# Kernel tuning notes

Measured on AMD Instinct MI355X. Metric: run time of the kernel, lower is better.

Reference implementation:

```python
"""Hybrid bidirectional encoder trunk.

DEPTH layers, each a single pre-RMSNorm mixer sub-layer with two parallel branches:
  A: bidirectional chunked gated linear attention (GLA)
  B: bidirectional grouped-query attention with per-head QK RMSNorm and 2-D axial rotary positions
Both branches read the same normalised input through ONE combined input projection.
Each branch is SiLU-gated and projected to D_MODEL. The branches are then merged by
per-channel sigmoid gates computed from the input. One output projection and a residual
add follow. A final RMSNorm closes the trunk.

The same parameters are applied to two request groups:
  x_prompt (BATCH, SEQ, D_MODEL)        -> y_prompt (BATCH, SEQ, D_MODEL)
  x_sample (DEC_BATCH, DEC_SEQ, D_MODEL) -> y_sample (DEC_BATCH, DEC_SEQ, D_MODEL)
"""
import jax, jax.numpy as jnp
from jax import lax

D_MODEL = 1024
BATCH = 4
SEQ = 4096
DEPTH = 4
DEC_BATCH = 8
DEC_SEQ = 2048

GRID_W = 64
EPS = 1e-6
GLA_HEADS = 4
GLA_KEY_DIM = D_MODEL // 2
GLA_VALUE_DIM = D_MODEL
GLA_DK = GLA_KEY_DIM // GLA_HEADS
GLA_DV = GLA_VALUE_DIM // GLA_HEADS
GATE_RANK = 16
GATE_NORMALIZER = 16.0
GLA_CHUNK = 64
ATT_HEAD_DIM = 64
ATT_Q_HEADS = D_MODEL // ATT_HEAD_DIM
ATT_KV_HEADS = 4
ATT_GROUP = ATT_Q_HEADS // ATT_KV_HEADS
ATT_Q_DIM = ATT_Q_HEADS * ATT_HEAD_DIM
ATT_KV_DIM = ATT_KV_HEADS * ATT_HEAD_DIM
ROPE_AXIS_DIM = ATT_HEAD_DIM // 2
ROPE_THETA = 10000.0
Q_BLOCK = 128
IN_SIZES = (GLA_KEY_DIM, GLA_KEY_DIM, GLA_VALUE_DIM, GATE_RANK, GATE_RANK, GLA_VALUE_DIM,
            ATT_Q_DIM, ATT_KV_DIM, ATT_KV_DIM, ATT_Q_DIM, D_MODEL, D_MODEL)
IN_DIM = sum(IN_SIZES)


def rmsnorm(x, g):
    xf = x.astype(jnp.float32)
    y = xf * lax.rsqrt(jnp.mean(xf * xf, axis=-1, keepdims=True) + EPS)
    return (y * g.astype(jnp.float32)).astype(x.dtype)


def split_points():
    pts, acc = [], 0
    for s in IN_SIZES[:-1]:
        acc += s
        pts.append(acc)
    return pts


def gla_scan(q, k, v, g, strict):
    '''Chunked gated linear attention in one direction (increasing t).
    q, k, g: (B, H, T, dk) float32, with g the per-channel log decay (<= 0); v: (B, H, T, dv).
    o_i = sum_{j <= i} (q_i * exp(b_i - b_j)) . k_j v_j   (j < i if strict), where b = cumsum(g).'''
    B, H, T, dk = q.shape
    dv = v.shape[-1]
    n = T // GLA_CHUNK

    def to_chunks(a):
        return jnp.moveaxis(a.reshape(B, H, n, GLA_CHUNK, a.shape[-1]), 2, 0)

    idx = jnp.arange(GLA_CHUNK)
    mask = (idx[:, None] > idx[None, :]) if strict else (idx[:, None] >= idx[None, :])

    def step(S, inp):
        qi, ki, vi, gi = inp
        b = jnp.cumsum(gi, axis=2)
        diff = b[:, :, :, None, :] - b[:, :, None, :, :]
        decay = jnp.exp(jnp.where(mask[None, None, :, :, None], diff, -jnp.inf))
        A = jnp.einsum('bhic,bhjc,bhijc->bhij', qi, ki, decay)
        o = (jnp.einsum('bhij,bhjv->bhiv', A, vi)
             + jnp.einsum('bhic,bhcv->bhiv', qi * jnp.exp(b), S))
        b_last = b[:, :, -1:, :]
        S = (jnp.exp(b_last[:, :, 0, :])[..., None] * S
             + jnp.einsum('bhjc,bhjv->bhcv', ki * jnp.exp(b_last - b), vi))
        return S, o

    S0 = jnp.zeros((B, H, dk, dv), jnp.float32)
    _, o = lax.scan(step, S0, (to_chunks(q), to_chunks(k), to_chunks(v), to_chunks(g)))
    return jnp.moveaxis(o, 0, 2).reshape(B, H, T, dv)


def gla_branch(qa, ka, va, gfl, gbl, za, w_gate_f, b_gate_f, w_gate_b, b_gate_b,
               gla_norm_g, w_branch_a):
    B, T, _ = qa.shape

    def heads(a, d):
        return a.reshape(B, T, GLA_HEADS, d).transpose(0, 2, 1, 3).astype(jnp.float32)

    q = heads(qa, GLA_DK) * (GLA_DK ** -0.5)
    k = heads(ka, GLA_DK)
    v = heads(va, GLA_DV)
    gf = heads(jax.nn.log_sigmoid((gfl @ w_gate_f + b_gate_f).astype(jnp.float32)) / GATE_NORMALIZER, GLA_DK)
    gb = heads(jax.nn.log_sigmoid((gbl @ w_gate_b + b_gate_b).astype(jnp.float32)) / GATE_NORMALIZER, GLA_DK)
    flip = lambda a: jnp.flip(a, axis=2)
    o_f = gla_scan(q, k, v, gf, False)
    o_b = flip(gla_scan(flip(q), flip(k), flip(v), flip(gb), True))
    o = (o_f + o_b).transpose(0, 2, 1, 3)
    o = rmsnorm(o, gla_norm_g).reshape(B, T, GLA_VALUE_DIM).astype(za.dtype)
    return (o * jax.nn.silu(za)) @ w_branch_a


def axial_rope_angles(T):
    rows = T // GRID_W
    r = jnp.repeat(jnp.arange(rows, dtype=jnp.float32), GRID_W)
    c = jnp.tile(jnp.arange(GRID_W, dtype=jnp.float32), rows)
    nf = ROPE_AXIS_DIM // 2
    inv = ROPE_THETA ** (-jnp.arange(nf, dtype=jnp.float32) / nf)
    return r[:, None] * inv, c[:, None] * inv


def rotate(xs, ang):
    half = xs.shape[-1] // 2
    cos = jnp.cos(ang)[None, :, None, :]
    sin = jnp.sin(ang)[None, :, None, :]
    x1, x2 = xs[..., :half], xs[..., half:]
    return jnp.concatenate([x1 * cos - x2 * sin, x2 * cos + x1 * sin], axis=-1)


def apply_axial_rope(x, ang_r, ang_c):
    xf = x.astype(jnp.float32)
    out = jnp.concatenate([rotate(xf[..., :ROPE_AXIS_DIM], ang_r),
                           rotate(xf[..., ROPE_AXIS_DIM:], ang_c)], axis=-1)
    return out.astype(x.dtype)


def block_attention(q, k, v):
    '''Bidirectional GQA swept over 128-query blocks. q (B,T,Hq,dh), k/v (B,T,Hkv,dh).'''
    B, T, _, dh = q.shape
    nb = T // Q_BLOCK
    qb = jnp.moveaxis(q.reshape(B, nb, Q_BLOCK, ATT_KV_HEADS, ATT_GROUP, dh), 1, 0)
    scale = ATT_HEAD_DIM ** -0.5

    def one(qblk):
        s = jnp.einsum('bqkgd,bskd->bkgqs', qblk, k).astype(jnp.float32) * scale
        p = jax.nn.softmax(s, axis=-1)
        return jnp.einsum('bkgqs,bskd->bqkgd', p.astype(v.dtype), v)

    o = lax.map(one, qb)
    return jnp.moveaxis(o, 0, 1).reshape(B, T, ATT_Q_DIM)


def attn_branch(qb, kb, vb, zb, q_norm_g, k_norm_g, w_branch_b):
    B, T, _ = qb.shape
    q = rmsnorm(qb.reshape(B, T, ATT_Q_HEADS, ATT_HEAD_DIM), q_norm_g)
    k = rmsnorm(kb.reshape(B, T, ATT_KV_HEADS, ATT_HEAD_DIM), k_norm_g)
    v = vb.reshape(B, T, ATT_KV_HEADS, ATT_HEAD_DIM)
    ang_r, ang_c = axial_rope_angles(T)
    q = apply_axial_rope(q, ang_r, ang_c)
    k = apply_axial_rope(k, ang_r, ang_c)
    o = block_attention(q, k, v)
    return (o * jax.nn.silu(zb)) @ w_branch_b


def layer(x, norm_g, w_in, w_gate_f, b_gate_f, w_gate_b, b_gate_b, gla_norm_g,
          q_norm_g, k_norm_g, w_branch_a, w_branch_b, w_out):
    h = rmsnorm(x, norm_g)
    proj = h @ w_in
    qa, ka, va, gfl, gbl, za, qb, kb, vb, zb, ma, mb = jnp.split(proj, split_points(), axis=-1)
    ya = gla_branch(qa, ka, va, gfl, gbl, za, w_gate_f, b_gate_f, w_gate_b, b_gate_b,
                    gla_norm_g, w_branch_a)
    yb = attn_branch(qb, kb, vb, zb, q_norm_g, k_norm_g, w_branch_b)
    merged = jax.nn.sigmoid(ma) * ya + jax.nn.sigmoid(mb) * yb
    return x + merged @ w_out


def trunk(x, norm_g, w_in, w_gate_f, b_gate_f, w_gate_b, b_gate_b, gla_norm_g,
          q_norm_g, k_norm_g, w_branch_a, w_branch_b, w_out, final_norm_g):
    for l in range(DEPTH):
        x = layer(x, norm_g[l], w_in[l], w_gate_f[l], b_gate_f[l], w_gate_b[l], b_gate_b[l],
                  gla_norm_g[l], q_norm_g[l], k_norm_g[l], w_branch_a[l], w_branch_b[l], w_out[l])
    return rmsnorm(x, final_norm_g)


def setup_inputs(seed: int = 0) -> dict:
    key = jax.random.key(seed)
    ks = jax.random.split(key, 16)
    f32 = jnp.float32
    nrm = lambda k, shape, s: jax.random.normal(k, shape, f32) * s
    return {
        'x_prompt': nrm(ks[0], (BATCH, SEQ, D_MODEL), 1.0),
        'x_sample': nrm(ks[1], (DEC_BATCH, DEC_SEQ, D_MODEL), 1.0),
        'norm_g': 1.0 + nrm(ks[2], (DEPTH, D_MODEL), 0.02),
        'w_in': nrm(ks[3], (DEPTH, D_MODEL, IN_DIM), D_MODEL ** -0.5),
        'w_gate_f': nrm(ks[4], (DEPTH, GATE_RANK, GLA_KEY_DIM), GATE_RANK ** -0.5),
        'b_gate_f': nrm(ks[5], (DEPTH, GLA_KEY_DIM), 0.1),
        'w_gate_b': nrm(ks[6], (DEPTH, GATE_RANK, GLA_KEY_DIM), GATE_RANK ** -0.5),
        'b_gate_b': nrm(ks[7], (DEPTH, GLA_KEY_DIM), 0.1),
        'gla_norm_g': 1.0 + nrm(ks[8], (DEPTH, GLA_DV), 0.02),
        'q_norm_g': 1.0 + nrm(ks[9], (DEPTH, ATT_HEAD_DIM), 0.02),
        'k_norm_g': 1.0 + nrm(ks[10], (DEPTH, ATT_HEAD_DIM), 0.02),
        'w_branch_a': nrm(ks[11], (DEPTH, GLA_VALUE_DIM, D_MODEL), GLA_VALUE_DIM ** -0.5),
        'w_branch_b': nrm(ks[12], (DEPTH, ATT_Q_DIM, D_MODEL), ATT_Q_DIM ** -0.5),
        'w_out': nrm(ks[13], (DEPTH, D_MODEL, D_MODEL), D_MODEL ** -0.5),
        'final_norm_g': 1.0 + nrm(ks[14], (D_MODEL,), 0.02),
    }


def reference(x_prompt, x_sample, norm_g, w_in, w_gate_f, b_gate_f, w_gate_b, b_gate_b,
              gla_norm_g, q_norm_g, k_norm_g, w_branch_a, w_branch_b, w_out, final_norm_g):
    y_prompt = trunk(x_prompt, norm_g, w_in, w_gate_f, b_gate_f, w_gate_b, b_gate_b, gla_norm_g,
                     q_norm_g, k_norm_g, w_branch_a, w_branch_b, w_out, final_norm_g)
    y_sample = trunk(x_sample, norm_g, w_in, w_gate_f, b_gate_f, w_gate_b, b_gate_b, gla_norm_g,
                     q_norm_g, k_norm_g, w_branch_a, w_branch_b, w_out, final_norm_g)
    return (y_prompt, y_sample)
```

## Files before the change

### kernel.hip

```cpp
#include <hip/hip_runtime.h>
#include <hip/hip_cooperative_groups.h>
#include <hip/hip_bf16.h>
#include <cstdio>
#include <cstdint>
#include <cmath>
namespace cg = cooperative_groups;

#define LAS __attribute__((address_space(3)))
#define GAS __attribute__((address_space(1)))
typedef unsigned short bf16_t;
typedef short bf16x8 __attribute__((ext_vector_type(8)));
typedef float f32x4 __attribute__((ext_vector_type(4)));
typedef float f32x2 __attribute__((ext_vector_type(2)));
typedef float f32x16 __attribute__((ext_vector_type(16)));
typedef unsigned u32x4 __attribute__((ext_vector_type(4)));
typedef unsigned u32x2 __attribute__((ext_vector_type(2)));
typedef __bf16 bf16x2_t __attribute__((ext_vector_type(2)));

constexpr int DM = 1024, NTOK = 16384, DEPTH = 4, IN_DIM = 7712, LDP = 7936;
constexpr int C_QA = 0, C_KA = 512, C_VA = 1024, C_QB = 2048, C_KB = 3072, C_VB = 3328, C_ZA = 3584, C_ZB = 4608, C_MA = 5632, C_MB = 6656, C_GL = 7680;
constexpr float EPS = 1e-6f;
constexpr float C2 = 0.125f * 1.4426950408889634f;
constexpr float LN2 = 0.6931471805599453f, LOG2E = 1.4426950408889634f;

// ... 365 lines not shown
    VRD(1); SBAR(); GAPA(C0 = MFMA32(kf[2], qr[1], C0),   P0[10], P0[11], P0[12], P0[13], pw1[0] = PKW(P0, 8), pw1[1] = PKW(P0, 10), pw1); \
    VRD(5); SBAR(); GAPA(C1 = MFMA32(kf[3], qr[1], C1),   P0[14], P0[15], P1[0], P1[1],   pw1[2] = PKW(P0, 12), pw1[3] = PKW(P0, 14), pw1); \
    VRD(2); SBAR(); GAPA(C0 = MFMA32(kf[4], qr[2], C0),   P1[2], P1[3], P1[4], P1[5],     pw2[0] = PKW(P1, 0), pw2[1] = PKW(P1, 2), pw2); \
    VRD(6); SBAR(); GAPA(C1 = MFMA32(kf[5], qr[2], C1),   P1[6], P1[7], P1[8], P1[9],     pw2[2] = PKW(P1, 4), pw2[3] = PKW(P1, 6), pw2); \
    VRD(3); SBAR(); GAPA(C0 = MFMA32(kf[6], qr[3], C0),   P1[10], P1[11], P1[12], P1[13], pw3[0] = PKW(P1, 8), pw3[1] = PKW(P1, 10), pw3); \
    VRD(7); SBAR(); GAPA(C1 = MFMA32(kf[7], qr[3], C1),   P1[14], P1[15], 0.f, 0.f,       pw3[2] = PKW(P1, 12), pw3[3] = PKW(P1, 14), pw3); \
    l_reg += sacc; \
    if (GK) { DMA_K((t) + 3, sl_cur); } if (GV) { DMA_V((t) + 1, sl_next); } \
    { float a = MX3(C0[0], C0[1], C1[0]), b = MX3(C0[2], C0[3], C1[1]); a = MX3(a, C1[2], C1[3]); \
      _Pragma("unroll") for (int r = 4; r < 16; r += 4) { a = MX3(a, C0[r], C0[r + 1]); b = MX3(b, C0[r + 2], C0[r + 3]); a = MX3(a, C1[r], C1[r + 1]); b = MX3(b, C1[r + 2], C1[r + 3]); } \
      float rm = __builtin_fmaxf(a, b); { auto rr = __builtin_amdgcn_permlane32_swap(__float_as_uint(rm), __float_as_uint(rm), false, false); rm = __builtin_fmaxf(__uint_as_float(rr[0]), __uint_as_float(rr[1])); } \
      resc = false; \
      if (__builtin_expect(__any(rm > (float)THRL), 0)) { const float dl = __builtin_fmaxf(rm, 0.f); mhat += dl; \
        _Pragma("unroll") for (int r = 0; r < 16; ++r) { C0[r] -= dl; C1[r] -= dl; } \
        _Pragma("unroll") for (int r = 0; r < 16; ++r) negm[r] = -mhat; asm volatile("" : "+v"(negm)); \
        const float f = __builtin_amdgcn_exp2f(-dl); l_reg *= f; if (hi == 0) wsf[r32] = f; resc = true; } } \
    SBAR(); \
    GAPB(o[0] = MFMA32(PAF(0), VFR(0), o[0]), C0, 0); \
    GAPB(o[1] = MFMA32(PAF(0), VFR(4), o[1]), C0, 4); \
    KRD(GL, 0); GAPB(o[0] = MFMA32(PAF(1), VFR(1), o[0]), C0, 8); \
    KRD(GL, 1); GAPB(o[1] = MFMA32(PAF(1), VFR(5), o[1]), C0, 12); \
    KRD(GL, 2); GAPB(o[0] = MFMA32(PAF(2), VFR(2), o[0]), C1, 0); \
    KRD(GL, 3); GAPB(o[1] = MFMA32(PAF(2), VFR(6), o[1]), C1, 4); \
    GAPB(o[0] = MFMA32(PAF(3), VFR(3), o[0]), C1, 8); \
    GAPB(o[1] = MFMA32(PAF(3), VFR(7), o[1]), C1, 12); \
    } while (0)
  int t = 1;
  for (; t + 5 < NT; t += 2) {
    STEP(pB0, pB1, pA0, pA1, t, true, true, true);     WAIT_BAR(2); RESC(); ROT();
    STEP(pA0, pA1, pB0, pB1, t + 1, true, true, true); WAIT_BAR(2); RESC(); ROT();
  }
  #define ENDW(tt) do { if ((tt) + 3 < NT) { WAIT_BAR(2); } else if ((tt) + 2 < NT) { WAIT_BAR(1); } else { WAIT_BAR(0); } } while (0)
  for (; t + 1 < NT; t += 2) {
    STEP(pB0, pB1, pA0, pA1, t, (t + 3 < NT), (t + 1 < NT), (t + 1 < NT));       ENDW(t);     RESC(); ROT();
    STEP(pA0, pA1, pB0, pB1, t + 1, (t + 4 < NT), (t + 2 < NT), (t + 2 < NT));   ENDW(t + 1); RESC(); ROT();
  }
  STEP(pB0, pB1, pA0, pA1, NT - 1, false, false, false); RESC();
  { float sacc = pB0[0] + pB0[1]; _Pragma("unroll") for (int r = 2; r < 16; ++r) sacc += pB0[r]; _Pragma("unroll") for (int r = 0; r < 16; ++r) sacc += pB1[r]; l_reg += sacc;
    pw0 = (u32x4){PKW(pB0, 0), PKW(pB0, 2), PKW(pB0, 4), PKW(pB0, 6)}; pw1 = (u32x4){PKW(pB0, 8), PKW(pB0, 10), PKW(pB0, 12), PKW(pB0, 14)}; pw2 = (u32x4){PKW(pB1, 0), PKW(pB1, 2), PKW(pB1, 4), PKW(pB1, 6)}; pw3 = (u32x4){PKW(pB1, 8), PKW(pB1, 10), PKW(pB1, 12), PKW(pB1, 14)};
    SBAR(); pv(o, vb0 + sl_cur, PAF(0), PAF(1), PAF(2), PAF(3)); }
  #undef PKW
  #undef PAF
  #undef VFR
  #undef PIN
  #undef MX3
  #undef GAPA
  #undef GAPB
  #undef EX
  #undef VRD
  #undef KRD
  #undef STEP
  #undef ENDW
  { auto rr = __builtin_amdgcn_permlane32_swap(__float_as_uint(l_reg), __float_as_uint(l_reg), false, false); l_reg = __uint_as_float(rr[0]) + __uint_as_float(rr[1]); }
  if (hi == 0) wsf[32 + r32] = l_reg; asm volatile("s_waitcnt lgkmcnt(0)" ::: "memory");
  float rli[16];
  #pragma unroll
  for (int r = 0; r < 16; ++r) rli[r] = __builtin_amdgcn_rcpf(wsf[32 + crow(r, hi)]);
  bf16* Zw = Zu + (long)(wid * QBLK) * P;
  { bf16* stg = (bf16*)(shm + LDS_OST) + wid * 2048;
    #pragma unroll
    for (int r = 0; r < 16; ++r) { const int orow = crow(r, hi);
      #pragma unroll
      for (int d0 = 0; d0 < 2; ++d0) stg[orow * 64 + d0 * 32 + r32] = __float2bfloat16(o[d0][r] * rli[r]); }
    asm volatile("s_waitcnt lgkmcnt(0)" ::: "memory");
    #pragma unroll
    for (int i = 0; i < 4; ++i) { const int row = i * 8 + (lane >> 3), ch = lane & 7; const u32x4 v = *(const u32x4*)(stg + row * 64 + ch * 8);
      u32x4* zp = (u32x4*)(Zw + (long)row * P + ch * 8); const u32x4 z = *zp; u32x4 w;
      w.x = pk2(bflo(v.x) * silu(bflo(z.x)), bfhi(v.x) * silu(bfhi(z.x))); w.y = pk2(bflo(v.y) * silu(bflo(z.y)), bfhi(v.y) * silu(bfhi(z.y)));
      w.z = pk2(bflo(v.z) * silu(bflo(z.z)), bfhi(v.z) * silu(bfhi(z.z))); w.w = pk2(bflo(v.w) * silu(bflo(z.w)), bfhi(v.w) * silu(bfhi(z.w)));
      *zp = w; } }
  asm volatile("s_waitcnt vmcnt(0) lgkmcnt(0)\n\ts_barrier" ::: "memory");
  #undef DMA_K
  #undef DMA_V
  #undef START
  #undef RESC
  #undef ROT
}
#undef SBAR
#undef WAIT_BAR
}

#define XB_TMO      128
#define XB_XCNT(j)  (256  + 64 * (j))
#define XB_XSUB(j)  (1280 + 64 * (j))
#define XB_XGEN(j)  (2304 + 64 * (j))
#define XB_TOP      3328
#define XB_TOPGEN   3392
#define XCD_BAR_WORDS 3456
#define XB_SPIN_CAP (1u << 20)
__device__ __forceinline__ unsigned xb_ld(unsigned* p)              { return __hip_atomic_load(p, __ATOMIC_RELAXED, __HIP_MEMORY_SCOPE_AGENT); }
__device__ __forceinline__ unsigned xb_add(unsigned* p, unsigned v) { return __hip_atomic_fetch_add(p, v, __ATOMIC_RELAXED, __HIP_MEMORY_SCOPE_AGENT); }
__device__ __forceinline__ unsigned xb_xcc_id() { return (unsigned)__builtin_amdgcn_s_getreg((3 << 11) | 20) & 0xFu; }
#define XB_SPIN(cond, bar) do { unsigned _sp = 0; while (cond) { __builtin_amdgcn_s_sleep(1); \
    if ((++_sp & 255u) == 0u) { if (xb_ld(&(bar)[XB_TMO])) break; if (_sp > XB_SPIN_CAP) { atomicAdd(&(bar)[XB_TMO], 1u); break; } } } } while (0)
struct XcdBarrier { unsigned* bar; unsigned x; volatile LAS unsigned* st; };
__device__ __forceinline__ XcdBarrier xcd_barrier_post(unsigned* bar, volatile LAS unsigned* st) {
    XcdBarrier b; b.bar = bar; b.x = xb_xcc_id(); b.st = st;
    if (threadIdx.x == 0) (void)xb_add(&bar[XB_XCNT(b.x)], 1u);
    return b;
}
__device__ __forceinline__ void xcd_barrier_complete(unsigned* bar, unsigned x, unsigned& nloc, unsigned& nx) {
    const unsigned G = gridDim.x * gridDim.y * gridDim.z;
    unsigned sum, cnt, mine, sp = 0u;
    for (;;) {
        sum = 0u; cnt = 0u; mine = 0u;
#pragma unroll 1
        for (unsigned j = 0; j < 16; ++j) { const unsigned c = xb_ld(&bar[XB_XCNT(j)]); sum += c; cnt += (c > 0u) ? 1u : 0u; mine = (j == x) ? c : mine; }
        if (sum == G) break;
        __builtin_amdgcn_s_sleep(1);
        if ((++sp & 255u) == 0u) { if (xb_ld(&bar[XB_TMO])) break; if (sp > XB_SPIN_CAP) { atomicAdd(&bar[XB_TMO], 1u); break; } }
    }
    nloc = mine > 0u ? mine : 1u; nx = cnt > 0u ? cnt : 1u;
}
__device__ __forceinline__ void xcd_barrier(const XcdBarrier& b) {
    asm volatile("s_waitcnt vmcnt(0)" ::: "memory");
    __syncthreads();
    int t0 = threadIdx.x; asm volatile("" : "+v"(t0));
    if (t0 == 0) {
        unsigned* bar = b.bar;
        __builtin_amdgcn_s_waitcnt(0);
        unsigned nloc = b.st[0], nx = b.st[1];
        if (nloc == 0u) { xcd_barrier_complete(bar, b.x, nloc, nx); b.st[0] = nloc; b.st[1] = nx; }
        const unsigned old = xb_add(&bar[XB_XSUB(b.x)], 1u);
        const unsigned gen = old / nloc;
        if (old + 1u == (gen + 1u) * nloc) {
            __builtin_amdgcn_fence(__ATOMIC_RELEASE, "agent");
            asm volatile("s_waitcnt vmcnt(0)" ::: "memory");
            const unsigned og = xb_add(&bar[XB_TOP], 1u);
            const unsigned tg = og / nx;
            if (og + 1u == (tg + 1u) * nx) xb_add(&bar[XB_TOPGEN], 1u);
            else XB_SPIN(xb_ld(&bar[XB_TOPGEN]) == tg, bar);
            __builtin_amdgcn_fence(__ATOMIC_ACQUIRE, "agent");
            xb_add(&bar[XB_XGEN(b.x)], 1u);
            asm volatile("s_waitcnt vmcnt(0)" ::: "memory");
        } else {
            XB_SPIN(xb_ld(&bar[XB_XGEN(b.x)]) == gen, bar);
            __builtin_amdgcn_fence(__ATOMIC_ACQUIRE, "agent");
            asm volatile("s_waitcnt vmcnt(0)" ::: "memory");
        }
    }
    __syncthreads();
}

struct Args { const float* in[15]; float* out; unsigned char* ws; int ph_lo, ph_hi; };

__device__ __forceinline__ float wave_sum(float v) {
#pragma unroll
    for (int o = 1; o < 64; o <<= 1) v += __shfl_xor(v, o);
    return v;
}

__device__ __forceinline__ void tr_item(const float* W, int ldw, int k0, int n0, bf16_t* dst, int dpitch, const float* gk, float sc, LAS float* scr, int lane) {
#pragma unroll
    for (int i = 0; i < 32; ++i) { const int kk = 2 * i + (lane >> 5); float v = __builtin_nontemporal_load(W + (size_t)(k0 + kk) * ldw + n0 + (lane & 31)); if (gk) v *= gk[k0 + kk]; scr[kk * 33 + (lane & 31)] = v * sc; }
    asm volatile("s_waitcnt lgkmcnt(0)" ::: "memory");
    const int c = lane & 7;
#pragma unroll
    for (int j = 0; j < 4; ++j) { const int n = (lane >> 3) + 8 * j; const LAS float* s = scr + (8 * c) * 33 + n;
        u32x4 o; o.x = pk2(s[0 * 33], s[1 * 33]); o.y = pk2(s[2 * 33], s[3 * 33]); o.z = pk2(s[4 * 33], s[5 * 33]); o.w = pk2(s[6 * 33], s[7 * 33]);
        *(u32x4*)(dst + (size_t)n * dpitch + 8 * c) = o; }
    asm volatile("s_waitcnt lgkmcnt(0)" ::: "memory");
}
__device__ __forceinline__ int map_col(int n0) {
    if (n0 < 2048) return n0;
    if (n0 < 2080) return C_GL;
    if (n0 < 3104) return C_ZA + (n0 - 2080);
    if (n0 < 4128) return C_QB + (n0 - 3104);
    if (n0 < 4384) return C_KB + (n0 - 4128);
    if (n0 < 4640) return C_VB + (n0 - 4384);
    if (n0 < 5664) return C_ZB + (n0 - 4640);
    if (n0 < 6688) return C_MA + (n0 - 5664);
    return C_MB + (n0 - 6688);
}
constexpr int CV_IN = 16 * 241, CV_SQ = 16 * 32, CV_ITEMS = CV_IN + 3 * CV_SQ;
__device__ __forceinline__ void convert_item(const Args& args, int l, int r, bf16_t* WIN, bf16_t* WBR, bf16_t* WOUT, LAS float* scr, int lane) {
    if (r < CV_IN) { const int kb = r / 241, nb = r % 241, n0 = 32 * nb;
        tr_item(args.in[3] + (size_t)l * DM * IN_DIM, IN_DIM, 64 * kb, n0, WIN + (size_t)l * WIN_L + (size_t)map_col(n0) * DM + 64 * kb, DM, args.in[2] + l * DM, n0 < 512 ? 0.08838834764831845f : 1.f, scr, lane);
        return; }
    r -= CV_IN;
    const int which = r / CV_SQ; r %= CV_SQ; const int kb = r / 32, nb = r % 32;
    if (which == 0) tr_item(args.in[11] + (size_t)l * DM * DM, DM, 64 * kb, 32 * nb, WBR + (size_t)l * DM * 2048 + (size_t)(32 * nb) * 2048 + 64 * kb, 2048, nullptr, 1.f, scr, lane);
    else if (which == 1) tr_item(args.in[12] + (size_t)l * DM * DM, DM, 64 * kb, 32 * nb, WBR + (size_t)l * DM * 2048 + (size_t)(32 * nb) * 2048 + 1024 + 64 * kb, 2048, nullptr, 1.f, scr, lane);
    else tr_item(args.in[13] + (size_t)l * DM * DM, DM, 64 * kb, 32 * nb, WOUT + (size_t)l * DM * DM + (size_t)(32 * nb) * DM + 64 * kb, DM, nullptr, 1.f, scr, lane);
}

__device__ __forceinline__ void x_rows_to_bf16(const float* x, bf16_t* xb, float* ssp, int gw, int ngw, int lane) {
    for (int m = gw; m < NTOK; m += ngw) {
        const f32x4* xr = (const f32x4*)(x + (size_t)m * DM) + lane; f32x4 v[4]; float s = 0.f;
#pragma unroll
        for (int j = 0; j < 4; ++j) { v[j] = __builtin_nontemporal_load(xr + 64 * j); s += (v[j].x * v[j].x + v[j].y * v[j].y) + (v[j].z * v[j].z + v[j].w * v[j].w); }
        s = wave_sum(s);
        u32x2* o8 = (u32x2*)(xb + (size_t)m * DM) + lane;
#pragma unroll
        for (int j = 0; j < 4; ++j) { u32x2 w; w.x = pk2(v[j].x, v[j].y); w.y = pk2(v[j].z, v[j].w); o8[64 * j] = w; }
        if (lane < 16) ssp[(size_t)m * 16 + lane] = (lane == 0) ? s : 0.f;
    }
}

constexpr int PL_GL = 0, PL_TOT = 8192, PL_QF = 12288, PL_KF = PL_QF + 17408, PL_QB = PL_KF + 17408, PL_KB = PL_QB + 17408, PL_VT = PL_KB + 17408, PL_A = PL_VT + 36864, PL_END = PL_A + 9216;
static_assert(PL_END <= RING_BYTES, "prep LDS");
struct PrepIn { u32x2 gl; u32x4 v[4]; };
struct PrepW { float wf[16], wb[16], bf, bb; };
__device__ __forceinline__ void gla_prep_loadw(PrepW& w, const float* wgf, const float* bgf, const float* wgb, const float* bgb, int h) {
    int tid = threadIdx.x; asm volatile("" : "+v"(tid)); const int c = tid & 127;
#pragma unroll
    for (int r = 0; r < 16; ++r) { w.wf[r] = wgf[r * 512 + h * 128 + c]; w.wb[r] = wgb[r * 512 + h * 128 + c]; }
    w.bf = bgf[h * 128 + c]; w.bb = bgb[h * 128 + c];
}
__device__ __forceinline__ void gla_prep_load(PrepIn& in, const bf16_t* proj, int gc, int h) {
    int tid = threadIdx.x; asm volatile("" : "+v"(tid));
    const int row0 = gc * 64;
    { const int t = tid >> 3, r = (tid & 7) * 4; in.gl = *(const u32x2*)(proj + (size_t)(row0 + t) * LDP + C_GL + r); }
#pragma unroll
    for (int i = 0; i < 4; ++i) { const int idx = tid + 512 * i, t = idx & 63, dv = (idx >> 6) * 8; in.v[i] = *(const u32x4*)(proj + (size_t)(row0 + t) * LDP + C_VA + h * 256 + dv); }
}
__device__ __forceinline__ void gla_prep_tile(LAS unsigned char* lds, const PrepIn& in, const PrepW& pw, int gc, int h, bf16_t* proj,
                                              float* ef, float* eb, bf16_t* kltf, bf16_t* kltb, bf16_t* vtg, bf16_t* pst, int rmask) {
    int tid = threadIdx.x; asm volatile("" : "+v"(tid));
    const int lane = tid & 63, wave = tid >> 6, c = tid & 127, s = tid >> 7, l32 = lane & 31, hh = lane >> 5;
    const int row0 = gc * 64;
    LAS float* GLl = (LAS float*)(lds + PL_GL); LAS float* TOT = (LAS float*)(lds + PL_TOT);
    LAS bf16_t* QFl = (LAS bf16_t*)(lds + PL_QF); LAS bf16_t* KFl = (LAS bf16_t*)(lds + PL_KF); LAS bf16_t* QBl = (LAS bf16_t*)(lds + PL_QB); LAS bf16_t* KBl = (LAS bf16_t*)(lds + PL_KB);
    LAS bf16_t* VTl = (LAS bf16_t*)(lds + PL_VT); LAS bf16_t* Al = (LAS bf16_t*)(lds + PL_A);
    { const int t = tid >> 3, r = (tid & 7) * 4; const u32x2 g = in.gl;
      GLl[t * 32 + r] = bflo(g.x); GLl[t * 32 + r + 1] = bfhi(g.x); GLl[t * 32 + r + 2] = bflo(g.y); GLl[t * 32 + r + 3] = bfhi(g.y); }
#pragma unroll
    for (int i = 0; i < 4; ++i) { const int idx = tid + 512 * i, t = idx & 63, dv = (idx >> 6) * 8;
        const u32x4 v = in.v[i];
        VTl[(dv + 0) * 72 + t] = (bf16_t)(v.x & 0xffffu); VTl[(dv + 1) * 72 + t] = (bf16_t)(v.x >> 16);
        VTl[(dv + 2) * 72 + t] = (bf16_t)(v.y & 0xffffu); VTl[(dv + 3) * 72 + t] = (bf16_t)(v.y >> 16);
        VTl[(dv + 4) * 72 + t] = (bf16_t)(v.z & 0xffffu); VTl[(dv + 5) * 72 + t] = (bf16_t)(v.z >> 16);
        VTl[(dv + 6) * 72 + t] = (bf16_t)(v.w & 0xffffu); VTl[(dv + 7) * 72 + t] = (bf16_t)(v.w >> 16); }
    const float bfv = pw.bf, bbv = pw.bb;
    bf16_t qraw[16], kraw[16];
#pragma unroll
    for (int j = 0; j < 16; ++j) { qraw[j] = proj[(size_t)(row0 + 16 * s + j) * LDP + C_QA + h * 128 + c]; kraw[j] = proj[(size_t)(row0 + 16 * s + j) * LDP + C_KA + h * 128 + c]; }
    LDS_BARRIER();
    float pf[16], sb[16];
#pragma unroll
    for (int j = 0; j < 16; ++j) { const int t = 16 * s + j; float zf = bfv, zb = bbv;
#pragma unroll
        for (int r = 0; r < 16; r += 4) { const f32x4 ga = *(const LAS f32x4*)(GLl + t * 32 + r), gb2 = *(const LAS f32x4*)(GLl + t * 32 + 16 + r);
            zf += ga[0] * pw.wf[r] + ga[1] * pw.wf[r + 1] + ga[2] * pw.wf[r + 2] + ga[3] * pw.wf[r + 3]; zb += gb2[0] * pw.wb[r] + gb2[1] * pw.wb[r + 1] + gb2[2] * pw.wb[r + 2] + gb2[3] * pw.wb[r + 3]; }
        pf[j] = logsig(zf) * (1.f / 16.f); sb[j] = logsig(zb) * (1.f / 16.f); }
#pragma unroll
    for (int j = 1; j < 16; ++j) pf[j] += pf[j - 1];
#pragma unroll
    for (int j = 14; j >= 0; --j) sb[j] += sb[j + 1];
    TOT[(0 * 4 + s) * 128 + c] = pf[15]; TOT[(1 * 4 + s) * 128 + c] = sb[0];
    LDS_BARRIER();
    float offf = 0.f, allf = 0.f, offb = 0.f, allb = 0.f;
#pragma unroll
    for (int s2 = 0; s2 < 4; ++s2) { const float a = TOT[(0 * 4 + s2) * 128 + c], b = TOT[(1 * 4 + s2) * 128 + c]; allf += a; allb += b; if (s2 < s) offf += a; if (s2 > s) offb += b; }
    const float etf = fexp(allf), etb = fexp(allb);
    if (s == 0) { ef[(size_t)(gc * 4 + h) * 128 + c] = etf; eb[(size_t)(gc * 4 + h) * 128 + c] = etb; }
    unsigned klf[8], klb[8];
#pragma unroll
    for (int j = 0; j < 16; j += 2) {
        float o_klf[2], o_klb[2];
#pragma unroll
        for (int e = 0; e < 2; ++e) { const int t = 16 * s + j + e;
            const float q = bf2f(qraw[j + e]), k = bf2f(kraw[j + e]);
            const float bfw = offf + pf[j + e], bbw = offb + sb[j + e];
            const float Ef = fexp(bfw), Eb = fexp(bbw), rEf = __builtin_amdgcn_rcpf(Ef), rEb = __builtin_amdgcn_rcpf(Eb);
            const bf16_t qsf = f2bf(q * Ef), ksf = f2bf(k * rEf), qsb = f2bf(q * Eb), ksb = f2bf(k * rEb);
            o_klf[e] = k * (rEf * etf); o_klb[e] = k * (rEb * etb);
            pst[(size_t)((row0 + t) & rmask) * LDP + C_QA + h * 128 + c] = qsf; pst[(size_t)((row0 + t) & rmask) * LDP + C_KA + h * 128 + c] = qsb;
            QFl[t * 136 + c] = qsf; KFl[t * 136 + c] = ksf; QBl[t * 136 + c] = qsb; KBl[t * 136 + c] = ksb; }
        klf[j >> 1] = pk2(o_klf[0], o_klf[1]); klb[j >> 1] = pk2(o_klb[0], o_klb[1]);
    }
    { u32x4* d = (u32x4*)(kltf + ((size_t)(gc * 4 + h) * 128 + c) * 64 + 16 * s); d[0] = (u32x4){klf[0], klf[1], klf[2], klf[3]}; d[1] = (u32x4){klf[4], klf[5], klf[6], klf[7]};
      u32x4* d2 = (u32x4*)(kltb + ((size_t)(gc * 4 + h) * 128 + c) * 64 + 16 * s); d2[0] = (u32x4){klb[0], klb[1], klb[2], klb[3]}; d2[1] = (u32x4){klb[4], klb[5], klb[6], klb[7]}; }
    LDS_BARRIER();
    { const int dir = wave >> 2, bi = (wave >> 1) & 1, bj = wave & 1;
      const LAS bf16_t* Qt = dir ? QBl : QFl; const LAS bf16_t* Kt = dir ? KBl : KFl;
      f32x16 acc = f32x16{};
#pragma unroll
      for (int ks = 0; ks < 8; ++ks) { const bf16x8 a = *(const LAS bf16x8*)(Qt + (32 * bi + l32) * 136 + 16 * ks + 8 * hh); const bf16x8 b = *(const LAS bf16x8*)(Kt + (32 * bj + l32) * 136 + 16 * ks + 8 * hh); acc = MFMA32(a, b, acc); }
      const int jj = 32 * bj + l32;
#pragma unroll
      for (int r = 0; r < 16; ++r) { const int ii = 32 * bi + crow(r, hh); const bool keep = dir ? (jj > ii) : (jj <= ii); if (keep) Al[ii * 72 + jj] = f2bf(acc[r]); } }
    LDS_BARRIER();
    {
#pragma unroll
      for (int tb = 0; tb < 2; ++tb) { f32x16 acc = f32x16{};
#pragma unroll
        for (int ks = 0; ks < 4; ++ks) { const bf16x8 a = *(const LAS bf16x8*)(VTl + (32 * wave + l32) * 72 + 16 * ks + 8 * hh); const bf16x8 b = *(const LAS bf16x8*)(Al + (32 * tb + l32) * 72 + 16 * ks + 8 * hh); acc = MFMA32(a, b, acc); }
        bf16_t* op = pst + (size_t)((row0 + 32 * tb + l32) & rmask) * LDP + C_VA + h * 256 + 32 * wave + 4 * hh;
#pragma unroll
        for (int g = 0; g < 4; ++g) { u32x2 w; w.x = pk2(acc[4 * g], acc[4 * g + 1]); w.y = pk2(acc[4 * g + 2], acc[4 * g + 3]); *(u32x2*)(op + 8 * g) = w; } }
#pragma unroll
      for (int i = 0; i < 4; ++i) { const int idx = tid + 512 * i, dv = idx >> 3, tg = idx & 7;
        *(u32x4*)(vtg + ((size_t)(gc * 4 + h) * 256 + dv) * 64 + 8 * tg) = *(const LAS u32x4*)(VTl + dv * 72 + 8 * tg); } }
    LDS_BARRIER();
}

template <int NB>
__device__ __forceinline__ void qk_norm_items(bf16_t* proj, int it0, int itstride, int nitems, int T, const float* qg, const float* kg, const float* tabc, const float* tabs, int lane, bf16_t* pst, int rmask) {
    const int li = lane & 15, d0 = 4 * li, half = li >> 3, within = li & 7; const bool first = within < 4;
    bf16_t* p[NB]; bf16_t* pw[NB]; u32x2 u[NB]; f32x4 c4[NB], s4[NB]; bool isq[NB], ok[NB];
#pragma unroll
    for (int i = 0; i < NB; ++i) { const int it = it0 + i * itstride; ok[i] = it < nitems; const int itc = ok[i] ? it : 0; const int row = itc, grp = 4; isq[i] = false;
        p[i] = proj + (size_t)row * LDP + (grp < 4 ? C_QB + 256 * grp : C_KB) + 4 * lane; pw[i] = pst + (size_t)(row & rmask) * LDP + (grp < 4 ? C_QB + 256 * grp : C_KB) + 4 * lane; u[i] = *(const u32x2*)p[i];
        const int t = row % T; const int pos = half ? (t & 63) : (t >> 6);
        c4[i] = *(const f32x4*)(tabc + pos * 16 + 4 * (within & 3)); s4[i] = *(const f32x4*)(tabs + pos * 16 + 4 * (within & 3)); }
    const f32x4 gq = *(const f32x4*)(qg + d0), gk = *(const f32x4*)(kg + d0);
#pragma unroll
    for (int i = 0; i < NB; ++i) {
        float x[4] = {bflo(u[i].x), bfhi(u[i].x), bflo(u[i].y), bfhi(u[i].y)};
        float ss = (x[0] * x[0] + x[1] * x[1]) + (x[2] * x[2] + x[3] * x[3]);
        ss += __shfl_xor(ss, 1); ss += __shfl_xor(ss, 2); ss += __shfl_xor(ss, 4); ss += __shfl_xor(ss, 8);
        const float rs = __builtin_amdgcn_rsqf(ss * (1.f / 64.f) + EPS);
        const f32x4 g4 = isq[i] ? gq : gk; const float sc = isq[i] ? C2 : 1.f;
        float o[4];
#pragma unroll
        for (int e = 0; e < 4; ++e) { const float xn = x[e] * rs * g4[e]; const float pr = __shfl_xor(xn, 4);
            o[e] = (first ? (xn * c4[i][e] - pr * s4[i][e]) : (xn * c4[i][e] + pr * s4[i][e])) * sc; }
        u32x2 w; w.x = pk2(o[0], o[1]); w.y = pk2(o[2], o[3]); if (ok[i]) *(u32x2*)pw[i] = w;
    }
}

constexpr int CH_CB = 36864, CH_OFFK = 17408, CH_OFFE = 17408 + 18432;
__device__ __forceinline__ void gla_chain(LAS unsigned char* lds, int ci, int nchunk, bf16_t* proj, const bf16_t* kltf, const bf16_t* kltb, const bf16_t* vtg, const float* ef, const float* eb, bf16_t* ob, bf16_t* of2, unsigned* done, bf16_t* dry = nullptr) {
    int tid = threadIdx.x; asm volatile("" : "+v"(tid));
    const int lane = tid & 63, wave = __builtin_amdgcn_readfirstlane(tid >> 6);
    const int dir = ci & 1, bh = ci >> 1, b = bh >> 2, h = bh & 3, l32 = lane & 31, hh = lane >> 5;
    const bf16_t* klt = dir ? kltb : kltf; const float* ee = dir ? eb : ef;
    const int qcol = (dir ? C_KA : C_QA) + h * 128;
    const int qt0 = tid >> 4, qc0 = tid & 15;
    const int kd0 = tid >> 3, kc0 = tid & 7;
    f32x16 S[4];
#pragma unroll
    for (int i = 0; i < 4; ++i) S[i] = f32x16{};
#define CH_GC(st) (b * nchunk + (dir ? (nchunk - 1 - (st)) : (st)))
#define CH_CLAMP(st) ((st) < nchunk ? (st) : nchunk - 1)
#define CH_LOAD_T(SET, st) do { const int gc_ = CH_GC(CH_CLAMP(st)); \
        q0##SET = *(const u32x4*)(proj + (size_t)(gc_ * 64 + qt0) * LDP + qcol + qc0 * 8); q1##SET = *(const u32x4*)(proj + (size_t)(gc_ * 64 + qt0 + 32) * LDP + qcol + qc0 * 8); \
        const bf16_t* kb_ = klt + (size_t)(gc_ * 4 + h) * 128 * 64; \
        k0##SET = *(const u32x4*)(kb_ + (size_t)kd0 * 64 + kc0 * 8); k1##SET = *(const u32x4*)(kb_ + (size_t)(kd0 + 64) * 64 + kc0 * 8); \
        if (tid < 32) en##SET = *(const f32x4*)(ee + (size_t)(gc_ * 4 + h) * 128 + tid * 4); } while (0)
#define CH_LOAD_V(SET, st) do { const int gc_ = CH_GC(CH_CLAMP(st)); _Pragma("unroll") for (int ks = 0; ks < 4; ++ks) vf##SET[ks] = *(const bf16x8*)(vtg + ((size_t)(gc_ * 4 + h) * 256 + 32 * wave + l32) * 64 + 16 * ks + 8 * hh); } while (0)
#define CH_STAGE(SET, buf) do { *(LAS u32x4*)((buf) + qt0 * 272 + qc0 * 16) = q0##SET; *(LAS u32x4*)((buf) + (qt0 + 32) * 272 + qc0 * 16) = q1##SET; \
        *(LAS u32x4*)((buf) + CH_OFFK + kd0 * 144 + kc0 * 16) = k0##SET; *(LAS u32x4*)((buf) + CH_OFFK + (kd0 + 64) * 144 + kc0 * 16) = k1##SET; \
        if (tid < 32) *(LAS f32x4*)((buf) + CH_OFFE + tid * 16) = en##SET; } while (0)
    u32x4 q0A, q1A, k0A, k1A, q0B, q1B, k0B, k1B; f32x4 enA = (f32x4){0.f, 0.f, 0.f, 0.f}, enB = enA; bf16x8 vfA[4], vfB[4];
    CH_LOAD_T(A, 0); CH_LOAD_V(A, 0);
    CH_STAGE(A, lds);
    CH_LOAD_T(B, 1); CH_LOAD_V(B, 1);
    __syncthreads();
#define CH_LDQ(bufi, blk_) do { _Pragma("unroll") for (int s_ = 0; s_ < 2; ++s_) _Pragma("unroll") for (int tb_ = 0; tb_ < 2; ++tb_) { \
        const LAS unsigned char* qp_ = cur + (32 * tb_ + l32) * 272 + (32 * (blk_) + 16 * s_ + 4 * hh) * 2; \
        const u32x2 lo_ = *(const LAS u32x2*)qp_, hi_ = *(const LAS u32x2*)(qp_ + 16); qv[bufi][s_][tb_] = (u32x4){lo_.x, lo_.y, hi_.x, hi_.y}; } } while (0)
#define CH_LDE(bufi, blk_) do { _Pragma("unroll") for (int g_ = 0; g_ < 4; ++g_) evv[bufi][g_] = *(const LAS f32x4*)(cur + CH_OFFE + (32 * (blk_) + 8 * g_ + 4 * hh) * 4); } while (0)
#define CH_LDK(bufi, blk_) do { _Pragma("unroll") for (int ks_ = 0; ks_ < 4; ++ks_) kfv[bufi][ks_] = *(const LAS bf16x8*)(cur + CH_OFFK + (32 * (blk_) + l32) * 144 + (16 * ks_ + 8 * hh) * 2); } while (0)
#define CH_STEP(st, CUR, NXT) do { \
        const int gc = CH_GC(st), row0 = gc * 64; \
        LAS unsigned char* cur = lds + ((st) & 1) * CH_CB; LAS unsigned char* nxt = lds + (((st) + 1) & 1) * CH_CB; \
        CH_LOAD_T(CUR, (st) + 2); \
        f32x16 ot[2]; ot[0] = f32x16{}; ot[1] = f32x16{}; \
        u32x4 qv[2][2][2]; bf16x8 kfv[2][4]; \
        CH_LDQ(0, 0); \
        _Pragma("unroll") for (int blk = 0; blk < 4; ++blk) { \
            if (blk < 3) { CH_LDQ((blk + 1) & 1, blk + 1); } else { CH_LDK(0, 0); } \
            __builtin_amdgcn_sched_barrier(0); \
            _Pragma("unroll") for (int s = 0; s < 2; ++s) { \
                u32x4 pa; pa.x = pk2(S[blk][8 * s + 0], S[blk][8 * s + 1]); pa.y = pk2(S[blk][8 * s + 2], S[blk][8 * s + 3]); pa.z = pk2(S[blk][8 * s + 4], S[blk][8 * s + 5]); pa.w = pk2(S[blk][8 * s + 6], S[blk][8 * s + 7]); \
                const bf16x8 sa = __builtin_bit_cast(bf16x8, pa); \
                _Pragma("unroll") for (int tb = 0; tb < 2; ++tb) ot[tb] = MFMA32(sa, __builtin_bit_cast(bf16x8, qv[blk & 1][s][tb]), ot[tb]); } \
            __builtin_amdgcn_sched_barrier(0); } \
        _Pragma("unroll") for (int blk = 0; blk < 4; ++blk) _Pragma("unroll") for (int g = 0; g < 4; ++g) { const f32x4 ev = *(const LAS f32x4*)(cur + CH_OFFE + (32 * blk + 8 * g + 4 * hh) * 4); \
            S[blk][4 * g] *= ev[0]; S[blk][4 * g + 1] *= ev[1]; S[blk][4 * g + 2] *= ev[2]; S[blk][4 * g + 3] *= ev[3]; } \
        __builtin_amdgcn_sched_barrier(0); \
        _Pragma("unroll") for (int blk = 0; blk < 4; ++blk) { \
            if (blk < 3) { CH_LDK((blk + 1) & 1, blk + 1); } \
            __builtin_amdgcn_sched_barrier(0); \
            _Pragma("unroll") for (int ks = 0; ks < 4; ++ks) S[blk] = MFMA32(kfv[blk & 1][ks], vf##CUR[ks], S[blk]); \
            __builtin_amdgcn_sched_barrier(0); } \
        CH_LOAD_V(CUR, (st) + 2); \
        { bf16_t* obase = dry ? dry : (dir ? ob : of2); const int rmk = dry ? 4095 : -1; \
          _Pragma("unroll") for (int tb = 0; tb < 2; ++tb) { bf16_t* op = obase + (size_t)((row0 + 32 * tb + l32) & rmk) * DM + h * 256 + 32 * wave + 4 * hh; \
            _Pragma("unroll") for (int g = 0; g < 4; ++g) { u32x2 w; w.x = pk2(ot[tb][4 * g], ot[tb][4 * g + 1]); w.y = pk2(ot[tb][4 * g + 2], ot[tb][4 * g + 3]); *(u32x2*)(op + 8 * g) = w; } } } \
        CH_STAGE(NXT, nxt); \
        LDS_BARRIER(); } while (0)
    for (int step = 0; step < nchunk; step += 2) {
        CH_STEP(step, A, B);
        CH_STEP(step + 1, B, A);
    }
    if (done) {
        asm volatile("s_waitcnt vmcnt(0)" ::: "memory");
        __syncthreads();
        if (tid == 0) { __builtin_amdgcn_fence(__ATOMIC_RELEASE, "agent"); asm volatile("s_waitcnt vmcnt(0)" ::: "memory"); (void)xb_add(done + 64 * b, 1u); }
    }
#undef CH_GC
#undef CH_CLAMP
#undef CH_LOAD_T
#undef CH_LOAD_V
// ... 157 lines not shown
```

Baseline: 7.159 ms.

## Compute GLA gate low-rank projection with MFMA instead of scalar FMAs

The rank-16 gate projection in the GLA prep tile now runs on MFMA. Each wave packs a bf16 fragment of the gate weights, multiplies it against gate-input fragments loaded as 16-byte vectors, and stages the results in LDS (reusing the QF region) for the per-channel logsigmoid and cumsum. This replaces 32 scalar weight registers and the per-token FMA loops, cutting register pressure and ALU work. Separately, nontemporal loads in the weight transpose and the x-to-bf16 conversion become ordinary loads. Gate weights are now rounded to bf16, which slightly changes precision.

New measurement: 7.122 ms. About the same (-0.5%).

```diff
diff --git a/kernel.hip b/kernel.hip
--- a/kernel.hip
+++ b/kernel.hip
@@ -541,7 +541,7 @@
 
 __device__ __forceinline__ void tr_item(const float* W, int ldw, int k0, int n0, bf16_t* dst, int dpitch, const float* gk, float sc, LAS float* scr, int lane) {
 #pragma unroll
-    for (int i = 0; i < 32; ++i) { const int kk = 2 * i + (lane >> 5); float v = __builtin_nontemporal_load(W + (size_t)(k0 + kk) * ldw + n0 + (lane & 31)); if (gk) v *= gk[k0 + kk]; scr[kk * 33 + (lane & 31)] = v * sc; }
+    for (int i = 0; i < 32; ++i) { const int kk = 2 * i + (lane >> 5); float v = W[(size_t)(k0 + kk) * ldw + n0 + (lane & 31)]; if (gk) v *= gk[k0 + kk]; scr[kk * 33 + (lane & 31)] = v * sc; }
     asm volatile("s_waitcnt lgkmcnt(0)" ::: "memory");
     const int c = lane & 7;
 #pragma unroll
@@ -577,7 +577,7 @@
     for (int m = gw; m < NTOK; m += ngw) {
         const f32x4* xr = (const f32x4*)(x + (size_t)m * DM) + lane; f32x4 v[4]; float s = 0.f;
 #pragma unroll
-        for (int j = 0; j < 4; ++j) { v[j] = __builtin_nontemporal_load(xr + 64 * j); s += (v[j].x * v[j].x + v[j].y * v[j].y) + (v[j].z * v[j].z + v[j].w * v[j].w); }
+        for (int j = 0; j < 4; ++j) { v[j] = xr[64 * j]; s += (v[j].x * v[j].x + v[j].y * v[j].y) + (v[j].z * v[j].z + v[j].w * v[j].w); }
         s = wave_sum(s);
         u32x2* o8 = (u32x2*)(xb + (size_t)m * DM) + lane;
 #pragma unroll
@@ -588,18 +588,23 @@
 
 constexpr int PL_GL = 0, PL_TOT = 8192, PL_QF = 12288, PL_KF = PL_QF + 17408, PL_QB = PL_KF + 17408, PL_KB = PL_QB + 17408, PL_VT = PL_KB + 17408, PL_A = PL_VT + 36864, PL_END = PL_A + 9216;
 static_assert(PL_END <= RING_BYTES, "prep LDS");
-struct PrepIn { u32x2 gl; u32x4 v[4]; };
-struct PrepW { float wf[16], wb[16], bf, bb; };
+struct PrepIn { u32x4 gl[2]; u32x4 v[4]; };
+struct PrepW { u32x4 wfrag; float bf, bb; };
 __device__ __forceinline__ void gla_prep_loadw(PrepW& w, const float* wgf, const float* bgf, const float* wgb, const float* bgb, int h) {
-    int tid = threadIdx.x; asm volatile("" : "+v"(tid)); const int c = tid & 127;
-#pragma unroll
-    for (int r = 0; r < 16; ++r) { w.wf[r] = wgf[r * 512 + h * 128 + c]; w.wb[r] = wgb[r * 512 + h * 128 + c]; }
+    int tid = threadIdx.x; asm volatile("" : "+v"(tid)); const int c = tid & 127, lane = tid & 63, wave = tid >> 6, l32 = lane & 31, hh = lane >> 5, dir = wave >> 2, cb = wave & 3;
+    const float* wg = (dir ? wgb : wgf) + (size_t)(8 * hh) * 512 + h * 128 + 32 * cb + l32;
+    float t[8];
+#pragma unroll
+    for (int j = 0; j < 8; ++j) t[j] = wg[j * 512];
+    w.wfrag = (u32x4){pk2(t[0], t[1]), pk2(t[2], t[3]), pk2(t[4], t[5]), pk2(t[6], t[7])};
     w.bf = bgf[h * 128 + c]; w.bb = bgb[h * 128 + c];
 }
 __device__ __forceinline__ void gla_prep_load(PrepIn& in, const bf16_t* proj, int gc, int h) {
     int tid = threadIdx.x; asm volatile("" : "+v"(tid));
     const int row0 = gc * 64;
-    { const int t = tid >> 3, r = (tid & 7) * 4; in.gl = *(const u32x2*)(proj + (size_t)(row0 + t) * LDP + C_GL + r); }
+    { const int lane = tid & 63, l32 = lane & 31, hh = lane >> 5, dir = tid >> 8;
+#pragma unroll
+      for (int tb = 0; tb < 2; ++tb) in.gl[tb] = *(const u32x4*)(proj + (size_t)(row0 + 32 * tb + l32) * LDP + C_GL + 16 * dir + 8 * hh); }
 #pragma unroll
     for (int i = 0; i < 4; ++i) { const int idx = tid + 512 * i, t = idx & 63, dv = (idx >> 6) * 8; in.v[i] = *(const u32x4*)(proj + (size_t)(row0 + t) * LDP + C_VA + h * 256 + dv); }
 }
@@ -608,11 +613,15 @@
     int tid = threadIdx.x; asm volatile("" : "+v"(tid));
     const int lane = tid & 63, wave = tid >> 6, c = tid & 127, s = tid >> 7, l32 = lane & 31, hh = lane >> 5;
     const int row0 = gc * 64;
-    LAS float* GLl = (LAS float*)(lds + PL_GL); LAS float* TOT = (LAS float*)(lds + PL_TOT);
+    LAS float* TOT = (LAS float*)(lds + PL_TOT);
     LAS bf16_t* QFl = (LAS bf16_t*)(lds + PL_QF); LAS bf16_t* KFl = (LAS bf16_t*)(lds + PL_KF); LAS bf16_t* QBl = (LAS bf16_t*)(lds + PL_QB); LAS bf16_t* KBl = (LAS bf16_t*)(lds + PL_KB);
     LAS bf16_t* VTl = (LAS bf16_t*)(lds + PL_VT); LAS bf16_t* Al = (LAS bf16_t*)(lds + PL_A);
-    { const int t = tid >> 3, r = (tid & 7) * 4; const u32x2 g = in.gl;
-      GLl[t * 32 + r] = bflo(g.x); GLl[t * 32 + r + 1] = bfhi(g.x); GLl[t * 32 + r + 2] = bflo(g.y); GLl[t * 32 + r + 3] = bfhi(g.y); }
+    { LAS float* ZL = (LAS float*)(lds + PL_QF);
+      const int dir = wave >> 2, cb = wave & 3;
+#pragma unroll
+      for (int tb = 0; tb < 2; ++tb) { const f32x16 z = MFMA32(__builtin_bit_cast(bf16x8, in.gl[tb]), __builtin_bit_cast(bf16x8, pw.wfrag), f32x16{});
+#pragma unroll
+          for (int r = 0; r < 16; ++r) ZL[(dir * 64 + 32 * tb + crow(r, hh)) * 128 + 32 * cb + l32] = z[r]; } }
 #pragma unroll
     for (int i = 0; i < 4; ++i) { const int idx = tid + 512 * i, t = idx & 63, dv = (idx >> 6) * 8;
         const u32x4 v = in.v[i];
@@ -627,10 +636,8 @@
     LDS_BARRIER();
     float pf[16], sb[16];
 #pragma unroll
-    for (int j = 0; j < 16; ++j) { const int t = 16 * s + j; float zf = bfv, zb = bbv;
-#pragma unroll
-        for (int r = 0; r < 16; r += 4) { const f32x4 ga = *(const LAS f32x4*)(GLl + t * 32 + r), gb2 = *(const LAS f32x4*)(GLl + t * 32 + 16 + r);
-            zf += ga[0] * pw.wf[r] + ga[1] * pw.wf[r + 1] + ga[2] * pw.wf[r + 2] + ga[3] * pw.wf[r + 3]; zb += gb2[0] * pw.wb[r] + gb2[1] * pw.wb[r + 1] + gb2[2] * pw.wb[r + 2] + gb2[3] * pw.wb[r + 3]; }
+    for (int j = 0; j < 16; ++j) { const int t = 16 * s + j; const LAS float* ZL = (const LAS float*)(lds + PL_QF);
+        const float zf = bfv + ZL[t * 128 + c], zb = bbv + ZL[(64 + t) * 128 + c];
         pf[j] = logsig(zf) * (1.f / 16.f); sb[j] = logsig(zb) * (1.f / 16.f); }
 #pragma unroll
     for (int j = 1; j < 16; ++j) pf[j] += pf[j - 1];
```
